# Kernel tuning notes

Measured on AMD Instinct MI355X. Metric: run time of the kernel, lower is better.

The kernel has to match this reference:

```python
"""Hybrid diffusion / flow-matching backbone: 4 interleaved layers over latent tokens with an un-noised context prefix.

Layer i uses token mixer (i mod 2): 0 -> chunked gMLP spatial gating unit, 1 -> bidirectional S5 diagonal SSM.
Every token mixer is followed by a dense SwiGLU FFN. Every sub-layer is pre-normalised with RMSNorm and modulated
adaLN-style (shift, scale, gate) from SiLU(c) for latent tokens and from SiLU(c_ctx) for context tokens, using the
same per-layer linear map. Context tokens pass through the same layer weights and read only context tokens; latent
S5 scans start from the final context scan state of their own direction.

Inputs:  x (BATCH, SEQ, D_MODEL), c (BATCH, D_MODEL), ctx (BATCH, CTX_LEN, D_MODEL), c_ctx (D_MODEL,), weights.
Output:  latent stream (BATCH, SEQ, D_MODEL) after the final RMSNorm.
"""
import math
import jax
import jax.numpy as jnp
from jax import lax

D_MODEL = 2048
BATCH = 2
SEQ = 8192
DEPTH = 4

GRID_W = 64
CTX_LEN = 256
N_MIXERS = 2
CHUNK = 128
GM_WIDTH = 2 * D_MODEL
GM_HEADS = 16
GM_HEAD_DIM = GM_WIDTH // GM_HEADS
S5_WIDTH = D_MODEL
S5_GROUP = 16
S5_GROUPS = S5_WIDTH // S5_GROUP
S5_STATE = 64
FFN_HIDDEN = -(-8 * D_MODEL // (3 * 256)) * 256
N_GM_LAYERS = (DEPTH + 1) // 2
N_S5_LAYERS = DEPTH // 2
EPS = 1e-6


def rmsnorm(x, g):
    xf = x.astype(jnp.float32)
    y = xf * lax.rsqrt(jnp.mean(xf * xf, axis=-1, keepdims=True) + EPS)
    return (y * g.astype(jnp.float32)).astype(x.dtype)


def layernorm(x, g, b):
    xf = x.astype(jnp.float32)
    mu = jnp.mean(xf, axis=-1, keepdims=True)
    xc = xf - mu
    var = jnp.mean(xc * xc, axis=-1, keepdims=True)
    y = xc * lax.rsqrt(var + EPS) * g.astype(jnp.float32) + b.astype(jnp.float32)
    return y.astype(x.dtype)


def adaln(cond, w, b):
    m = jax.nn.silu(cond) @ w + b
    return jnp.split(m, 6, axis=-1)


def modulate(h, shift, scale):
    return h * (1 + scale) + shift


def sincos_2d(L):
    """Fixed 2D sin-cos absolute embedding of the latent grid, (L, D_MODEL)."""
    rows = L // GRID_W
    r, col = jnp.meshgrid(jnp.arange(rows, dtype=jnp.float32),
                          jnp.arange(GRID_W, dtype=jnp.float32), indexing='ij')
    r = r.reshape(-1)
    col = col.reshape(-1)
    q = D_MODEL // 4
    omega = 1.0 / (10000.0 ** (jnp.arange(q, dtype=jnp.float32) / q))

    def emb(p):
        ang = p[:, None] * omega[None, :]
        return jnp.concatenate([jnp.sin(ang), jnp.cos(ang)], axis=-1)

    return jnp.concatenate([emb(r), emb(col)], axis=-1)


def swiglu(h, w1, w3, w2):
    return (jax.nn.silu(h @ w1) * (h @ w3)) @ w2


def gmlp_mixer(h, w_in, ln_g, ln_b, w_s, b_s, w_out):
    """Chunked spatial gating unit: u * (W_s v + b), W_s per head group over CHUNK positions (bidirectional)."""
    bsz, L, _ = h.shape
    z = jax.nn.gelu(h @ w_in)
    u, v = jnp.split(z, 2, axis=-1)
    v = layernorm(v, ln_g, ln_b)
    n_chunks = L // CHUNK
    vc = v.reshape(bsz, n_chunks, CHUNK, GM_HEADS, GM_HEAD_DIM)
    s = jnp.einsum('hij,bcjhd->bcihd', w_s, vc) + b_s.T[None, None, :, :, None]
    return (u * s.reshape(bsz, L, GM_WIDTH)) @ w_out


def s5_discretize(a_re, a_im, log_dt, b_re, b_im):
    """Zero-order hold: A_bar = exp(dt A), B_bar = (A_bar - 1) / A * B. Per-group step size."""
    A = lax.complex(a_re.astype(jnp.float32), a_im.astype(jnp.float32))
    dt = jnp.exp(log_dt.astype(jnp.float32))[:, None]
    dtA = A * dt
    a_bar = jnp.exp(dtA)
    Bm = lax.complex(b_re.astype(jnp.float32), b_im.astype(jnp.float32))
    b_bar = ((a_bar - 1) / A)[..., None] * Bm
    return (dtA, a_bar, b_bar)


def _linrec_combine(e1, e2):
    a1, b1 = e1
    a2, b2 = e2
    return a1 * a2, a2 * b1 + b2


def s5_scan(u, h0, dtA, a_bar, b_bar, c_re, c_im, emit):
    """One-direction S5 scan. u (B, L, G, Q) float32, h0 (B, G, P) complex64.
    Associative scan over positions within CHUNK-sized blocks, state carried between blocks.
    Returns (Re(C h) of shape (B, L, G, Q) or None, final state (B, G, P))."""
    bsz, L = u.shape[0], u.shape[1]
    n_chunks = L // CHUNK
    uc = jnp.moveaxis(u.reshape(bsz, n_chunks, CHUNK, S5_GROUPS, S5_GROUP), 1, 0)
    decay = jnp.exp(jnp.arange(1, CHUNK + 1, dtype=jnp.float32)[:, None, None] * dtA)
    br, bi = jnp.real(b_bar), jnp.imag(b_bar)
    cr, ci = c_re.astype(jnp.float32), c_im.astype(jnp.float32)

    def body(h, uk):
        bu = lax.complex(jnp.einsum('gpq,btgq->btgp', br, uk),
                         jnp.einsum('gpq,btgq->btgp', bi, uk))
        a = jnp.broadcast_to(a_bar, bu.shape)
        _, hs = lax.associative_scan(_linrec_combine, (a, bu), axis=1)
        hs = hs + decay * h[:, None]
        y = (jnp.einsum('gqp,btgp->btgq', cr, jnp.real(hs))
             - jnp.einsum('gqp,btgp->btgq', ci, jnp.imag(hs))) if emit else None
        return hs[:, -1], y

    h_final, ys = lax.scan(body, h0, uc)
    y = jnp.moveaxis(ys, 0, 1).reshape(bsz, L, S5_GROUPS, S5_GROUP) if emit else None
    return y, h_final


def s5_readout(y_fwd, y_bwd, u, d, w_glu, dtype):
    """Sum of directions + D*u, then GELU and full GLU output projection."""
    y = y_fwd + y_bwd + u * d.astype(jnp.float32).reshape(S5_GROUPS, S5_GROUP)
    z = jax.nn.gelu(y.reshape(y.shape[0], y.shape[1], S5_WIDTH)).astype(dtype)
    a, g = jnp.split(z @ w_glu, 2, axis=-1)
    return a * jax.nn.sigmoid(g)


def s5_mixer(hl, hc, w_in, a_re, a_im, log_dt, b_re, b_im, c_re, c_im, d, w_glu, ctx_out):
    """Bidirectional S5 over context (alone) and latent (initialised from context final states).
    hl (B, L, D), hc (B, CTX_LEN, D). Per-direction params indexed [0]=forward, [1]=backward."""
    dirs = [s5_discretize(a_re[k], a_im[k], log_dt[k], b_re[k], b_im[k]) + (c_re[k], c_im[k])
            for k in range(2)]

    def proj(h):
        return (h @ w_in).astype(jnp.float32).reshape(h.shape[0], h.shape[1], S5_GROUPS, S5_GROUP)

    uc = proj(hc)
    ul = proj(hl)
    h0 = jnp.zeros((hc.shape[0], S5_GROUPS, S5_STATE), jnp.complex64)
    y_cf, h_cf = s5_scan(uc, h0, *dirs[0], ctx_out)
    y_cb, h_cb = s5_scan(uc[:, ::-1], h0, *dirs[1], ctx_out)
    y_lf, _ = s5_scan(ul, h_cf, *dirs[0], True)
    y_lb, _ = s5_scan(ul[:, ::-1], h_cb, *dirs[1], True)
    out_l = s5_readout(y_lf, y_lb[:, ::-1], ul, d, w_glu, hl.dtype)
    out_c = s5_readout(y_cf, y_cb[:, ::-1], uc, d, w_glu, hc.dtype) if ctx_out else None
    return out_l, out_c


def setup_inputs(seed: int = 0) -> dict:
    key = jax.random.key(seed)
    ks = jax.random.split(key, 32)
    f32 = jnp.float32
    D, F, EA, EB = D_MODEL, FFN_HIDDEN, GM_WIDTH, S5_WIDTH
    G, P, Q = S5_GROUPS, S5_STATE, S5_GROUP
    nrm = lambda k, shape, s: jax.random.normal(k, shape, f32) * s
    a_im = jnp.broadcast_to(math.pi * jnp.arange(P, dtype=f32), (N_S5_LAYERS, 2, G, P))
    return {
        "x": nrm(ks[0], (BATCH, SEQ, D), 1.0),
        "c": nrm(ks[1], (BATCH, D), 1.0),
        "ctx": nrm(ks[2], (BATCH, CTX_LEN, D), 1.0),
        "c_ctx": nrm(ks[3], (D,), 1.0),
        "ada_w": nrm(ks[4], (DEPTH, D, 6 * D), 0.5 * D ** -0.5),
        "ada_b": nrm(ks[5], (DEPTH, 6 * D), 0.01),
        "norm1_g": 1.0 + nrm(ks[6], (DEPTH, D), 0.02),
        "norm2_g": 1.0 + nrm(ks[7], (DEPTH, D), 0.02),
        "ffn_w1": nrm(ks[8], (DEPTH, D, F), D ** -0.5),
        "ffn_w3": nrm(ks[9], (DEPTH, D, F), D ** -0.5),
        "ffn_w2": nrm(ks[10], (DEPTH, F, D), F ** -0.5),
        "gm_w_in": nrm(ks[11], (N_GM_LAYERS, D, 2 * EA), D ** -0.5),
        "gm_ln_g": 1.0 + nrm(ks[12], (N_GM_LAYERS, EA), 0.02),
        "gm_ln_b": nrm(ks[13], (N_GM_LAYERS, EA), 0.02),
        "gm_w_s": nrm(ks[14], (N_GM_LAYERS, GM_HEADS, CHUNK, CHUNK), CHUNK ** -0.5),
        "gm_b_s": 1.0 + nrm(ks[15], (N_GM_LAYERS, GM_HEADS, CHUNK), 0.1),
        "gm_w_out": nrm(ks[16], (N_GM_LAYERS, EA, D), EA ** -0.5),
        "s5_w_in": nrm(ks[17], (N_S5_LAYERS, D, EB), D ** -0.5),
        "s5_a_re": -0.5 * jnp.exp(nrm(ks[18], (N_S5_LAYERS, 2, G, P), 0.05)),
        "s5_a_im": a_im,
        "s5_log_dt": jax.random.uniform(ks[19], (N_S5_LAYERS, 2, G), f32,
                                        math.log(1e-3), math.log(1e-1)),
        "s5_b_re": nrm(ks[20], (N_S5_LAYERS, 2, G, P, Q), (2 * Q) ** -0.5),
        "s5_b_im": nrm(ks[21], (N_S5_LAYERS, 2, G, P, Q), (2 * Q) ** -0.5),
        "s5_c_re": nrm(ks[22], (N_S5_LAYERS, 2, G, Q, P), P ** -0.5),
        "s5_c_im": nrm(ks[23], (N_S5_LAYERS, 2, G, Q, P), P ** -0.5),
        "s5_d": nrm(ks[24], (N_S5_LAYERS, EB), 1.0),
        "s5_w_glu": nrm(ks[25], (N_S5_LAYERS, EB, 2 * D), EB ** -0.5),
        "final_g": 1.0 + nrm(ks[26], (D,), 0.02),
    }


def reference(x, c, ctx, c_ctx, ada_w, ada_b, norm1_g, norm2_g, ffn_w1, ffn_w3, ffn_w2,
              gm_w_in, gm_ln_g, gm_ln_b, gm_w_s, gm_b_s, gm_w_out,
              s5_w_in, s5_a_re, s5_a_im, s5_log_dt, s5_b_re, s5_b_im, s5_c_re, s5_c_im, s5_d, s5_w_glu,
              final_g):
    L = x.shape[1]
    h = x + sincos_2d(L).astype(x.dtype)[None]
    hc = ctx
    s5_layers = [i for i in range(DEPTH) if i % N_MIXERS == 1]
    last_s5 = s5_layers[-1] if s5_layers else -1
    cond_l = c[:, None, :]
    cond_c = c_ctx[None, None, :]
    for i in range(DEPTH):
        ctx_read = i <= last_s5
        ctx_carry = i < last_s5
        j = i // N_MIXERS
        sh1, sc1, g1, sh2, sc2, g2 = adaln(cond_l, ada_w[i], ada_b[i])
        hin = modulate(rmsnorm(h, norm1_g[i]), sh1, sc1)
        if ctx_read:
            csh1, csc1, cg1, csh2, csc2, cg2 = adaln(cond_c, ada_w[i], ada_b[i])
            cin = modulate(rmsnorm(hc, norm1_g[i]), csh1, csc1)
        if i % N_MIXERS == 0:
            gm = (gm_w_in[j], gm_ln_g[j], gm_ln_b[j], gm_w_s[j], gm_b_s[j], gm_w_out[j])
            h = h + g1 * gmlp_mixer(hin, *gm)
            if ctx_carry:
                hc = hc + cg1 * gmlp_mixer(cin, *gm)
        else:
            out_l, out_c = s5_mixer(hin, cin, s5_w_in[j], s5_a_re[j], s5_a_im[j], s5_log_dt[j],
                                    s5_b_re[j], s5_b_im[j], s5_c_re[j], s5_c_im[j], s5_d[j],
                                    s5_w_glu[j], ctx_carry)
            h = h + g1 * out_l
            if ctx_carry:
                hc = hc + cg1 * out_c
        h = h + g2 * swiglu(modulate(rmsnorm(h, norm2_g[i]), sh2, sc2), ffn_w1[i], ffn_w3[i], ffn_w2[i])
        if ctx_carry:
            hc = hc + cg2 * swiglu(modulate(rmsnorm(hc, norm2_g[i]), csh2, csc2),
                                   ffn_w1[i], ffn_w3[i], ffn_w2[i])
    return rmsnorm(h, final_g)
```

## Files before the change

### kernel.hip

```cpp
#include <hip/hip_runtime.h>
#include <cstdio>
#include <cstdint>
namespace pg8 {
#define PG8_LAS __attribute__((address_space(3)))
typedef unsigned short bf16_t;
typedef short bf16x8 __attribute__((ext_vector_type(8)));
typedef float f32x4 __attribute__((ext_vector_type(4)));
typedef unsigned u32x4 __attribute__((ext_vector_type(4)));
constexpr int BM = 256, BK = 64, HALF = 128, HTB = HALF * BK * 2  , STAGE_BYTES = 8 * HTB, NXCD = 8, WGM = 8;

__host__ __device__ __forceinline__ int lds_byte(int r, int c) { const int st = (r >> 4) * 2 + (c >> 5), rr = r & 15, cc = c & 31, ob = rr * 64 + cc * 2; return st * 1024 + (ob ^ (((ob >> 9) & 1) << 5)); }
__host__ __device__ __forceinline__ void stage_rc(int b, int& R, int& C) { const int st = b / 1024, sb = b % 1024, swz = sb ^ (((sb >> 9) & 1) << 5); R = (st >> 1) * 16 + swz / 64; C = (st & 1) * 32 + (swz % 64) / 2; }
__host__ __device__ __forceinline__ int perm32(int rho) { const int n = rho >> 4, i = rho & 15; return 8 * (i >> 2) + 4 * n + (i & 3); }

struct Unit { int pm, pn; int koff; };
struct Gemm { const bf16_t* A; const bf16_t* Bt; int M, N, K; int lda, ldb; };

struct StaticOrder {
    int nM, nN, nwg, G, c;
    __host__ __device__ void init(int M, int N, int G_, int c_) { nM = M / BM; nN = N / BM; nwg = nM * nN; G = G_; c = c_; }
    __host__ __device__ bool next(int i, Unit& u) const {
        const long L = (long)i * G + c; if (L >= nwg) return false;
        int wgid = (int)L; { const int q = nwg / NXCD, r = nwg % NXCD, xcd = wgid % NXCD, off = wgid / NXCD; wgid = (xcd < r ? xcd * (q + 1) : r * (q + 1) + (xcd - r) * q) + off; }
        const int nig = WGM * nN, gid = wgid / nig, fm = gid * WGM, gsz = (nM - fm) < WGM ? (nM - fm) : WGM;
        u.pm = fm + ((wgid % nig) % gsz); u.pn = (wgid % nig) / gsz; u.koff = 0; return true;
    }
    __device__ __forceinline__ void a_ready(const Unit&) const {}
    __device__ __forceinline__ void done(const Unit&) const {}
};

__device__ __forceinline__ unsigned cvt_pk_bf16(float lo, float hi) { unsigned r; asm volatile("v_cvt_pk_bf16_f32 %0, %1, %2" : "=v"(r) : "v"(lo), "v"(hi)); return r; }
typedef float f32x2 __attribute__((ext_vector_type(2)));
__device__ __forceinline__ f32x2 gelu_pk(f32x2 v) {
    const f32x2 av = __builtin_elementwise_abs(v), d = av * 0.2316418882f + 1.0f;
    f32x2 t; t.x = __builtin_amdgcn_rcpf(d.x); t.y = __builtin_amdgcn_rcpf(d.y);
    f32x2 q = t * 0.5307027145f + (-0.7265760135f); q = q * t + 0.7107068705f; q = q * t + (-0.142248368f); q = q * t + 0.127414796f; q = q * t;
    const f32x2 s = (v * v) * (-0.72134752044f);
    f32x2 e; e.x = __builtin_amdgcn_exp2f(s.x); e.y = __builtin_amdgcn_exp2f(s.y);
    const f32x2 m = v * (q * e), r = v - m;
    f32x2 o; o.x = v.x < 0.f ? m.x : r.x; o.y = v.y < 0.f ? m.y : r.y; return o;
}


__device__ __forceinline__ float sigmoid_f(float x) { return __builtin_amdgcn_rcpf(1.0f + __builtin_amdgcn_exp2f(-1.44269504f * x)); }
__device__ __forceinline__ float silu_f(float x) { return x * sigmoid_f(x); }
__device__ __forceinline__ float gelu_tanh_f(float x) { const float u = x * (1.0f + 0.044715f * x * x); return x * __builtin_amdgcn_rcpf(1.0f + __builtin_amdgcn_exp2f(-2.30220820f * u)); }
__device__ __forceinline__ int row_set(int pm) { return pm < 32 ? 0 : (pm < 64 ? 1 : 2); }

struct EpiPlainBf16 {
    static constexpr bool PERM = true, AFTER_DRAIN = false;
    bf16_t* O; int ldc;
    __device__ __forceinline__ void operator()(const f32x4 (&acc)[2][2][4][2], const Unit& u, int wr, int wc, int fr, int fq) const {
        const int row0 = u.pm * BM + wr * 64 + fr, col0 = u.pn * BM + wc * 32 + 8 * fq;
#pragma unroll
        for (int ai = 0; ai < 2; ++ai)
#pragma unroll
            for (int m = 0; m < 4; ++m) { bf16_t* rowp = O + (size_t)(row0 + ai * HALF + m * 16) * ldc + col0;
#pragma unroll
                for (int bj = 0; bj < 2; ++bj) { const f32x4 v0 = acc[ai][bj][m][0], v1 = acc[ai][bj][m][1];
                    u32x4 w; w.x = cvt_pk_bf16(v0[0], v0[1]); w.y = cvt_pk_bf16(v0[2], v0[3]); w.z = cvt_pk_bf16(v1[0], v1[1]); w.w = cvt_pk_bf16(v1[2], v1[3]);
                    *(u32x4*)(rowp + bj * HALF) = w; } }
    }
};
struct EpiG1 {
    static constexpr bool PERM = true, AFTER_DRAIN = false;
    bf16_t* U; bf16_t* V; float* vstat;
    __device__ __forceinline__ void operator()(const f32x4 (&acc)[2][2][4][2], const Unit& u, int wr, int wc, int fr, int fq) const {
        const bool isv = u.pn >= 16;
        const int row0 = u.pm * BM + wr * 64 + fr, col0 = (u.pn & 15) * BM + wc * 32 + 8 * fq;
        bf16_t* base = isv ? V : U;
#pragma unroll
        for (int ai = 0; ai < 2; ++ai)
#pragma unroll
            for (int m = 0; m < 4; ++m) { const int row = row0 + ai * HALF + m * 16; bf16_t* rowp = base + (size_t)row * 4096 + col0; float s = 0.f, ss = 0.f;
#pragma unroll
                for (int bj = 0; bj < 2; ++bj) { f32x4 v0 = acc[ai][bj][m][0], v1 = acc[ai][bj][m][1];
#pragma unroll
                    for (int e = 0; e < 4; ++e) { v0[e] = gelu_tanh_f(v0[e]); v1[e] = gelu_tanh_f(v1[e]); s += v0[e] + v1[e]; ss += v0[e] * v0[e] + v1[e] * v1[e]; }
                    u32x4 w; w.x = cvt_pk_bf16(v0[0], v0[1]); w.y = cvt_pk_bf16(v0[2], v0[3]); w.z = cvt_pk_bf16(v1[0], v1[1]); w.w = cvt_pk_bf16(v1[2], v1[3]);
                    *(u32x4*)(rowp + bj * HALF) = w; }
                if (isv) { s += __shfl_xor(s, 16); s += __shfl_xor(s, 32); ss += __shfl_xor(ss, 16); ss += __shfl_xor(ss, 32);
                    if (fq == 0) { f32x2 o; o.x = s; o.y = ss; *(f32x2*)(vstat + ((size_t)row * 64 + (u.pn - 16) * 4 + wc) * 2) = o; } } }
    }
};
typedef _Float16 h16x8 __attribute__((ext_vector_type(8)));
struct EpiResid {
    static constexpr bool PERM = true, AFTER_DRAIN = false;
    _Float16* H; const float* gate; int dry;
    __device__ __forceinline__ void operator()(const f32x4 (&acc)[2][2][4][2], const Unit& u, int wr, int wc, int fr, int fq) const {
        if (dry) return;
        const int row0 = u.pm * BM + wr * 64 + fr, col0 = u.pn * BM + wc * 32 + 8 * fq;
        const float* g = gate + row_set(u.pm) * (6 * 2048) + col0;
        f32x4 gv[2][2];
#pragma unroll
        for (int bj = 0; bj < 2; ++bj)
#pragma unroll
            for (int n = 0; n < 2; ++n) gv[bj][n] = *(const f32x4*)(g + bj * HALF + n * 4);
#pragma unroll
        for (int ai = 0; ai < 2; ++ai)
#pragma unroll
            for (int m = 0; m < 4; ++m) { _Float16* rowp = H + (size_t)(row0 + ai * HALF + m * 16) * 2048 + col0;
#pragma unroll
                for (int bj = 0; bj < 2; ++bj) { h16x8* p = (h16x8*)(rowp + bj * HALF); h16x8 hv = *p;
#pragma unroll
                    for (int e = 0; e < 4; ++e) { hv[e] = (_Float16)((float)hv[e] + gv[bj][0][e] * acc[ai][bj][m][0][e]); hv[4 + e] = (_Float16)((float)hv[4 + e] + gv[bj][1][e] * acc[ai][bj][m][1][e]); }
                    *p = hv; } }
    }
};
struct EpiSwiGLU {
    static constexpr bool PERM = true, AFTER_DRAIN = false;
    bf16_t* O;
    __device__ __forceinline__ void operator()(const f32x4 (&acc)[2][2][4][2], const Unit& u, int wr, int wc, int fr, int fq) const {
        const int row0 = u.pm * BM + wr * 64 + fr, col0 = u.pn * HALF + wc * 32 + 8 * fq;
#pragma unroll
        for (int ai = 0; ai < 2; ++ai)
#pragma unroll
            for (int m = 0; m < 4; ++m) { bf16_t* rowp = O + (size_t)(row0 + ai * HALF + m * 16) * 5632 + col0;
                f32x4 a0 = acc[ai][0][m][0], a1 = acc[ai][0][m][1]; const f32x4 b0 = acc[ai][1][m][0], b1 = acc[ai][1][m][1];
#pragma unroll
                for (int e = 0; e < 4; ++e) { a0[e] = silu_f(a0[e]) * b0[e]; a1[e] = silu_f(a1[e]) * b1[e]; }
                u32x4 w; w.x = cvt_pk_bf16(a0[0], a0[1]); w.y = cvt_pk_bf16(a0[2], a0[3]); w.z = cvt_pk_bf16(a1[0], a1[1]); w.w = cvt_pk_bf16(a1[2], a1[3]);
                *(u32x4*)rowp = w; }
    }
};
struct EpiGluResid {
    static constexpr bool PERM = true, AFTER_DRAIN = false;
    _Float16* H; const float* gate; int dry;
    __device__ __forceinline__ void operator()(const f32x4 (&acc)[2][2][4][2], const Unit& u, int wr, int wc, int fr, int fq) const {
        if (dry) return;
        const int row0 = u.pm * BM + wr * 64 + fr, col0 = u.pn * HALF + wc * 32 + 8 * fq;
        const float* g = gate + row_set(u.pm) * (6 * 2048) + col0;
        f32x4 gv[2];
#pragma unroll
        for (int n = 0; n < 2; ++n) gv[n] = *(const f32x4*)(g + n * 4);
#pragma unroll
        for (int ai = 0; ai < 2; ++ai)
#pragma unroll
            for (int m = 0; m < 4; ++m) { h16x8* p = (h16x8*)(H + (size_t)(row0 + ai * HALF + m * 16) * 2048 + col0); h16x8 hv = *p;
#pragma unroll
                for (int n = 0; n < 2; ++n) { const f32x4 a = acc[ai][0][m][n], gg = acc[ai][1][m][n];
#pragma unroll
                    for (int e = 0; e < 4; ++e) hv[4 * n + e] = (_Float16)((float)hv[4 * n + e] + gv[n][e] * a[e] * sigmoid_f(gg[e])); }
                *p = hv; }
    }
};

struct GroupOrder {
    int G, c;
    __host__ __device__ void init(int G_, int c_) { G = G_; c = c_; }
    __host__ __device__ bool next(int i, Unit& u) const { const int L = i * G + c; if (L >= 512) return false; u.pm = L; u.pn = L >> 2; u.koff = 0; return true; }
    __device__ __forceinline__ void a_ready(const Unit&) const {}
    __device__ __forceinline__ void done(const Unit&) const {}
};
struct EpiS5In {
    static constexpr bool PERM = true, AFTER_DRAIN = false;
    bf16_t* XL; bf16_t* XC;
    __device__ __forceinline__ void operator()(const f32x4 (&acc)[2][2][4][2], const Unit& u, int wr, int wc, int fr, int fq) const {
        const int row0 = u.pm * BM + wr * 64 + fr;
#pragma unroll
        for (int ai = 0; ai < 2; ++ai)
#pragma unroll
// ... 585 lines not shown
    }
}
__device__ __forceinline__ void s5_combine_phase(const Args& a, int sl, int vcu, int G) {
    PHASE_IDS; const int gw = vcu * NWAVES + wave, ngw = G * NWAVES;
    const float* YF = (const float*)(a.ws + WS_YF); const float* YB = (const float*)(a.ws + WS_YB); const bf16* U = (const bf16*)(a.ws + WS_SU); bf16* Z = (bf16*)(a.ws + WS_SZ);
    const GAS f32x4* dp = (const GAS f32x4*)(a.in[I_SD] + sl * D) + lane;
    for (int row = gw; row < M; row += ngw) {
        const GAS f32x4* yf = (const GAS f32x4*)(YF + (size_t)row * D) + lane; const GAS f32x4* yb = (const GAS f32x4*)(YB + (size_t)row * D) + lane;
        const GAS v2u* up = (const GAS v2u*)(U + (size_t)row * D) + lane; GAS v2u* zp = (GAS v2u*)(Z + (size_t)row * D) + lane;
#pragma unroll
        for (int j = 0; j < 8; ++j) { const f32x4 f = yf[64 * j], bk = yb[64 * j], dd = dp[64 * j]; const v2u uu = up[64 * j];
            f32x4 u4; u4.x = __builtin_bit_cast(float, uu.x << 16); u4.y = __builtin_bit_cast(float, uu.x & 0xffff0000u); u4.z = __builtin_bit_cast(float, uu.y << 16); u4.w = __builtin_bit_cast(float, uu.y & 0xffff0000u);
            const f32x4 y = f + bk + u4 * dd;
            v2u o; o.x = pk2(pg8::gelu_tanh_f(y.x), pg8::gelu_tanh_f(y.y)); o.y = pk2(pg8::gelu_tanh_f(y.z), pg8::gelu_tanh_f(y.w)); zp[64 * j] = o; }
    }
}

__device__ __forceinline__ f32x2 cmul(f32x2 a, f32x2 b) { f32x2 r; r.x = a.x * b.x - a.y * b.y; r.y = a.x * b.y + a.y * b.x; return r; }
__device__ __forceinline__ void s5_precompute(const Args& a, LAS unsigned char* lds, int wg, int nwg) {
    PHASE_IDS;
    LAS f32x2* apw = (LAS f32x2*)lds;
    LAS f32x2* bbl = apw + 2 * 17 * 64;
    LAS f32x2* ccl = bbl + 2 * 64 * 16;
    LAS float* ktab = (LAS float*)(ccl + 2 * 16 * 64);
    for (int item = wg; item < 2 * SG; item += nwg) {
        const int sl = item >> 7, g = item & 127;
        if (tid < 128) { const int d = tid >> 6, p = tid & 63, pg = (sl * 2 + d) * SG + g, i = pg * SP + p;
            const float dt = expf(a.in[I_SLDT][pg]), are = a.in[I_SARE][i], aim = a.in[I_SAIM][i];
            for (int l = 0; l <= 16; ++l) { const float e = expf((float)l * (dt * are)), th = (float)l * (dt * aim); f32x2 o; o.x = e * cosf(th); o.y = e * sinf(th); apw[(d * 17 + l) * 64 + p] = o; }
            const f32x2 ab = apw[(d * 17 + 1) * 64 + p];
            const float nr = ab.x - 1.0f, ni = ab.y, den = 1.0f / (are * are + aim * aim);
            f32x2 coef; coef.x = (nr * are + ni * aim) * den; coef.y = (ni * are - nr * aim) * den;
            for (int q = 0; q < SQ; ++q) { f32x2 bq; bq.x = a.in[I_SBRE][(size_t)i * SQ + q]; bq.y = a.in[I_SBIM][(size_t)i * SQ + q]; bbl[(d * 64 + p) * 16 + q] = cmul(coef, bq); }
            ((f32x2*)(a.ws + WS_A16))[i] = apw[(d * 17 + 16) * 64 + p]; }
        for (int e = tid; e < 2 * 16 * 64; e += NTHR) { const int d = e >> 10, q = (e >> 6) & 15, p = e & 63; const size_t ci = ((size_t)((sl * 2 + d) * SG + g) * SQ + q) * SP + p;
            f32x2 o; o.x = a.in[I_SCRE][ci]; o.y = a.in[I_SCIM][ci]; ccl[e] = o; }
        __syncthreads();
        for (int o = tid; o < 8192; o += NTHR) { const int d = o >> 12, l = (o >> 8) & 15, q = (o >> 4) & 15, qp = o & 15; float acc = 0.f;
            for (int p = 0; p < 64; ++p) { const f32x2 ca = cmul(ccl[(d * 16 + q) * 64 + p], apw[(d * 17 + l) * 64 + p]), bb = bbl[(d * 64 + p) * 16 + qp]; acc += ca.x * bb.x - ca.y * bb.y; }
            ktab[o] = acc; }
        __syncthreads();
        bf16* MoutT = (bf16*)(a.ws + WS_MOUTT) + (size_t)(sl * SG + g) * 256 * 512;
        bf16* M2T = (bf16*)(a.ws + WS_M2T) + (size_t)(sl * SG + g) * 256 * 256;
        for (int ch = tid; ch < 256 * 64; ch += NTHR) { const int n = ch >> 6, jj = ch & 63, t = n >> 4, q = n & 15; float v[8];
            if (jj < 32) { const int s = jj >> 1, q0 = 8 * (jj & 1);
#pragma unroll
                for (int e = 0; e < 8; ++e) { const int qp = q0 + e;
                    v[e] = s < t ? ktab[((0 * 16 + (t - s)) * 16 + q) * 16 + qp] : (s > t ? ktab[((1 * 16 + (s - t)) * 16 + q) * 16 + qp]
                         : ktab[(0 * 16 * 16 + q) * 16 + qp] + ktab[((16) * 16 + q) * 16 + qp] + (q == qp ? a.in[I_SD][sl * D + 16 * g + q] : 0.f)); }
            } else { const int j2 = jj - 32, d = j2 >> 4, p0 = (j2 & 15) * 4, ex = d == 0 ? t + 1 : 16 - t;
#pragma unroll
                for (int pp = 0; pp < 4; ++pp) { const f32x2 ca = cmul(ccl[(d * 16 + q) * 64 + p0 + pp], apw[(d * 17 + ex) * 64 + p0 + pp]); v[2 * pp] = ca.x; v[2 * pp + 1] = -ca.y; } }
            v4u w; w.x = pk2(v[0], v[1]); w.y = pk2(v[2], v[3]); w.z = pk2(v[4], v[5]); w.w = pk2(v[6], v[7]);
            *(GAS v4u*)(MoutT + (size_t)n * 512 + 8 * jj) = w; }
        for (int ch = tid; ch < 256 * 32; ch += NTHR) { const int n = ch >> 5, jj = ch & 31, d = n >> 7, p = (n & 127) >> 1, im = n & 1, s = jj >> 1, q0 = 8 * (jj & 1), ex = d == 0 ? 15 - s : s; float v[8];
            const f32x2 ap = apw[(d * 17 + ex) * 64 + p];
#pragma unroll
            for (int e = 0; e < 8; ++e) { const f32x2 r = cmul(ap, bbl[(d * 64 + p) * 16 + q0 + e]); v[e] = im ? r.y : r.x; }
            v4u w; w.x = pk2(v[0], v[1]); w.y = pk2(v[2], v[3]); w.z = pk2(v[4], v[5]); w.w = pk2(v[6], v[7]);
            *(GAS v4u*)(M2T + (size_t)n * 256 + 8 * jj) = w; }
        __syncthreads();
    }
}
template <bool OUT> __device__ __forceinline__ void s5_ctx_gemm(const Args& a, int sl, int wg, int nwg) {
    PHASE_IDS;
    constexpr int K = OUT ? 512 : 256;
    const int r = lane & 31, hh = lane >> 5;
    for (int g = wg; g < SG; g += nwg) {
        const GAS bf16x8* ap = (const GAS bf16x8*)((const bf16*)(a.ws + WS_XC) + (size_t)(g * 32 + r) * 512 + 8 * hh);
        const bf16* Bt = OUT ? (const bf16*)(a.ws + WS_MOUTT) + (size_t)(sl * SG + g) * 256 * 512 : (const bf16*)(a.ws + WS_M2T) + (size_t)(sl * SG + g) * 256 * 256;
        const GAS bf16x8* bp = (const GAS bf16x8*)(Bt + (size_t)(32 * wave + r) * K + 8 * hh);
        f32x16 acc;
#pragma unroll
        for (int i = 0; i < 16; ++i) acc[i] = 0.f;
#pragma unroll 8
        for (int ks = 0; ks < K / 16; ++ks) acc = __builtin_amdgcn_mfma_f32_32x32x16_bf16(ap[2 * ks], bp[2 * ks], acc, 0, 0, 0);
        const int n = 32 * wave + r;
#pragma unroll
        for (int i = 0; i < 16; ++i) { const int c = (i & 3) + 8 * (i >> 2) + 4 * hh;
            if (OUT) { const int t = n >> 4, q = n & 15; ((GAS bf16*)(a.ws + WS_Z))[(size_t)(ML + 16 * c + t) * D + 16 * g + q] = (bf16)f2bf(pg8::gelu_tanh_f(acc[i])); }
            else ((GAS bf16*)(a.ws + WS_SC))[(size_t)(g * 32 + c) * 256 + n] = (bf16)f2bf(acc[i]); }
    }
}
__device__ __forceinline__ void s5_carry_phase(const Args& a, int sl, int wg, int nwg) {
    PHASE_IDS;
    if (wave >= 2) return;
    for (int item = wg * 2 + wave; item < 2 * 2 * SG; item += nwg * 2) {
        const int b = item & 1, d = (item >> 1) & 1, g = item >> 2;
        const f32x2 a16 = ((const f32x2*)(a.ws + WS_A16))[(size_t)((sl * 2 + d) * SG + g) * SP + lane];
        const GAS unsigned* SLw = (const GAS unsigned*)(a.ws + WS_SL) + (size_t)(g * 1024 + b * 512) * 128 + d * 64 + lane;
        const GAS unsigned* SCw = (const GAS unsigned*)(a.ws + WS_SC) + (size_t)(g * 32 + b * 16) * 128 + d * 64 + lane;
        GAS unsigned* XLw = (GAS unsigned*)(a.ws + WS_XL) + (size_t)(g * 1024 + b * 512) * 256 + 128 + d * 64 + lane;
        GAS unsigned* XCw = (GAS unsigned*)(a.ws + WS_XC) + (size_t)(g * 32 + b * 16) * 256 + 128 + d * 64 + lane;
        float hr = 0.f, hi = 0.f;
        unsigned b0[16], b1[16], b2[16];
#define S5_CIDX(bi, j) ((bi) == 0 ? (d ? 15 - (j) : (j)) : (d ? 511 - (((bi) - 1) * 16 + (j)) : ((bi) - 1) * 16 + (j)))
#define S5_LOAD(bi, arr) do { _Pragma("unroll") for (int j = 0; j < 16; ++j) { const int ci = S5_CIDX(bi, j); arr[j] = (bi) == 0 ? SCw[(size_t)ci * 128] : SLw[(size_t)ci * 128]; } } while (0)
#define S5_PROC(bi, arr) do { _Pragma("unroll") for (int j = 0; j < 16; ++j) { const int ci = S5_CIDX(bi, j); const unsigned hw = pk2(hr, hi); \
            if ((bi) == 0) XCw[(size_t)ci * 256] = hw; else XLw[(size_t)ci * 256] = hw; \
            const float sr = __builtin_bit_cast(float, arr[j] << 16), si = __builtin_bit_cast(float, arr[j] & 0xffff0000u); \
            const float nr = a16.x * hr - a16.y * hi + sr, ni = a16.x * hi + a16.y * hr + si; hr = nr; hi = ni; } } while (0)
        S5_LOAD(0, b0); S5_LOAD(1, b1); S5_LOAD(2, b2);
#pragma unroll 1
        for (int it = 0; it < 11; ++it) { const int bi = 3 * it;
            S5_PROC(bi, b0);     if (bi + 3 < 33) S5_LOAD(bi + 3, b0);
            S5_PROC(bi + 1, b1); if (bi + 4 < 33) S5_LOAD(bi + 4, b1);
            S5_PROC(bi + 2, b2); if (bi + 5 < 33) S5_LOAD(bi + 5, b2);
        }
#undef S5_CIDX
#undef S5_LOAD
#undef S5_PROC
    }
}

__device__ __forceinline__ void probe_flush(const Args& a, int vcu, int G) {
    PHASE_IDS; const int gt = vcu * NTHR + tid, ngt = G * NTHR;
    const GAS f32x4* p1 = (const GAS f32x4*)a.in[I_W1]; const GAS f32x4* p3 = (const GAS f32x4*)a.in[I_W3];
    f32x4 s = {0.f, 0.f, 0.f, 0.f};
    const int n4 = 4 * 2048 * 5632 / 4;
#pragma unroll 8
    for (int i = gt; i < n4; i += ngt) { s += p1[i]; s += p3[i]; }
    if (s.x + s.y + s.z + s.w == 1.2345e30f) ((float*)(a.ws + WS_CTL))[1000 + (tid & 7)] = s.x;
    __syncthreads();
}

#ifndef GEMM_ALIGN
#define GEMM_ALIGN true
#endif
#ifndef GEMM_SP2
#define GEMM_SP2 true
#endif
#ifndef MK_ONE_LAUNCH
#define MK_ONE_LAUNCH 1
#endif
constexpr int N_PHASES = 2 + 2 * 16;

__global__ void __launch_bounds__(NTHR, 2) fwd_kernel(Args args) {
    extern __shared__ __attribute__((aligned(16))) unsigned char lds_raw[];
    LAS unsigned char* lds = (LAS unsigned char*)lds_raw;
    const int tid = threadIdx.x;
    const int G = gridDim.x, bx = blockIdx.x;
    const int vcu = (G % 8 == 0) ? (bx % 8) * (G / 8) + bx / 8 : bx;
    unsigned char* ws = args.ws;
    volatile LAS unsigned* MISC = (volatile LAS unsigned*)(lds + MISC_OFF);
    for (int u = tid; u < (LDS_BYTES - LDSCTL_OFF) / 4; u += NTHR) ((LAS unsigned*)(lds + LDSCTL_OFF))[u] = 0u;
    __syncthreads();
    const int lo = args.ph_lo, hi = args.ph_hi;
    XcdBarrier bar; bar.bar = (unsigned*)(ws + WS_CTL) + CW_BAR; bar.x = 0; bar.st = nullptr;
    if (hi - lo > 1) bar = xcd_barrier_post((unsigned*)(ws + WS_CTL) + CW_BAR, MISC + 8);
#define RUN(k) (lo <= (k) && (k) < hi)
#ifndef PROBE_MASK
#define PROBE_MASK 0
#endif
#define REP(kind) for (int rep = 0, nrep = 1 + ((PROBE_MASK >> (kind)) & 1); rep < nrep; ++rep)
#ifndef PROBE_WET
#define PROBE_WET 0
#endif
#define GATE(p) ((PROBE_WET && rep) ? (const float*)(ws + WS_CTL + 512 * 1024) : (p))
#define DRY (PROBE_WET ? 0 : rep)
#ifndef PROBE_FLUSH
#define PROBE_FLUSH 0
#endif
#define REPSYNC() do { if (rep + 1 < nrep) { __syncthreads(); if (PROBE_FLUSH == 1) probe_flush(args, vcu, G); } else if (PROBE_FLUSH == 2) { __syncthreads(); probe_flush(args, vcu, G); } } while (0)
#define SEAM(k) do { if (RUN(k) && RUN((k) + 1)) { xcd_barrier(bar); if ((PROBE_MASK >> 12) & 1) xcd_barrier(bar); } } while (0)
    _Float16* H = (_Float16*)(ws + WS_H); pg8::bf16_t* XN = (pg8::bf16_t*)(ws + WS_XN);
    const float* MOD = (const float*)(ws + WS_MOD);

#ifndef NO_PRO
    if (RUN(0)) REP(0) {
        adaln_items(args, lds, vcu, G);
        transpose_items(args, lds, vcu, G);
        small_prologue(args, vcu, G);
#if !S5_NAIVE
        __syncthreads();
        s5_precompute(args, lds, vcu, G);
#endif
        REPSYNC();
    }
#endif
    SEAM(0);
    if (RUN(1)) REP(1) norm_phase<true>(args, args.in[I_N1G], MOD, 0, vcu, G);
    SEAM(1);

#ifdef UNROLL_LP
#pragma unroll
#else
#pragma unroll 1
#endif
    for (int lp = 0; lp < 2; ++lp) {
        const int pb = 2 + lp * 16;
        {
            const int layer = 2 * lp; const float* modl = MOD + (size_t)layer * 3 * 12288;
            if (RUN(pb + 0)) { REP(2) {
                pg8::Gemm g{XN, (const pg8::bf16_t*)(ws + WS_WGIN) + (size_t)lp * 8192 * 2048, M, 8192, D}; pg8::StaticOrder S; S.init(M, 8192, G, bx);
                pg8::EpiG1 E{(pg8::bf16_t*)(ws + WS_ZU), (pg8::bf16_t*)(ws + WS_ZV), (float*)(ws + WS_VSTAT)};
                pg8::gemm_phase<pg8::EpiG1, pg8::StaticOrder, GEMM_ALIGN, GEMM_SP2>(lds + RING_OFF, g, S, E);
                REPSYNC(); }
            }
            SEAM(pb + 0);
            #ifndef NO_SGU
            if (RUN(pb + 1)) REP(3) sgu_phase(args, lp, lds, bx, G, rep);
#endif
            SEAM(pb + 1);
            if (RUN(pb + 2)) { REP(4) {
                pg8::Gemm g{(const pg8::bf16_t*)(ws + WS_ZU), (const pg8::bf16_t*)(ws + WS_WGOUT) + (size_t)lp * 2048 * 4096, ML, D, EA}; pg8::StaticOrder S; S.init(ML, D, G, bx);
                pg8::EpiResid E{H, GATE(modl + 2 * D), DRY};
                pg8::gemm_phase<pg8::EpiResid, pg8::StaticOrder, GEMM_ALIGN, GEMM_SP2>(lds + RING_OFF, g, S, E);
                __syncthreads();
                pg8::Gemm gc{(const pg8::bf16_t*)(ws + WS_ZU), (const pg8::bf16_t*)(ws + WS_WGOUT) + (size_t)lp * 2048 * 4096, M, D, 512, EA, EA}; pg8::SliceOrder SS; SS.init(G, bx, 8, 512);
                pg8::EpiSlab ES{(float*)(ws + WS_SLAB), 1024};
                pg8::gemm_phase<pg8::EpiSlab, pg8::SliceOrder, GEMM_ALIGN, GEMM_SP2>(lds + RING_OFF, gc, SS, ES);
                REPSYNC(); }
            }
            SEAM(pb + 2);
            if (RUN(pb + 3)) REP(1) norm_phase<false>(args, args.in[I_N2G] + layer * D, modl, 1, vcu, G, rep ? 0 : 8, modl + 2 * 12288 + 2 * D);
            SEAM(pb + 3);
            if (RUN(pb + 4)) { REP(5) {
                pg8::Gemm g{XN, (const pg8::bf16_t*)(ws + WS_WF13) + (size_t)layer * 11264 * 2048, M, 2 * FF, D}; pg8::StaticOrder S; S.init(M, 2 * FF, G, bx);
                pg8::EpiSwiGLU E{(pg8::bf16_t*)(ws + WS_HID)};
                pg8::gemm_phase<pg8::EpiSwiGLU, pg8::StaticOrder, GEMM_ALIGN, GEMM_SP2>(lds + RING_OFF, g, S, E);
                REPSYNC(); }
            }
            SEAM(pb + 4);
            if (RUN(pb + 5)) { REP(6) {
                pg8::Gemm g{(const pg8::bf16_t*)(ws + WS_HID), (const pg8::bf16_t*)(ws + WS_WF2) + (size_t)layer * 2048 * 5632, ML, D, FF}; pg8::StaticOrder S; S.init(ML, D, G, bx);
                pg8::EpiResid E{H, GATE(modl + 5 * D), DRY};
                pg8::gemm_phase<pg8::EpiResid, pg8::StaticOrder, GEMM_ALIGN, GEMM_SP2>(lds + RING_OFF, g, S, E);
                if (true) { __syncthreads();
                pg8::Gemm gc{(const pg8::bf16_t*)(ws + WS_HID), (const pg8::bf16_t*)(ws + WS_WF2) + (size_t)layer * 2048 * 5632, M, D, 512, FF, FF}; pg8::SliceOrder SS; SS.init(G, bx, 11, 512);
                pg8::EpiSlab ES{(float*)(ws + WS_SLAB), 1024};
                pg8::gemm_phase<pg8::EpiSlab, pg8::SliceOrder, GEMM_ALIGN, GEMM_SP2>(lds + RING_OFF, gc, SS, ES); }
                REPSYNC(); }
            }
            SEAM(pb + 5);
            if (RUN(pb + 6)) REP(1) norm_phase<false>(args, args.in[I_N1G] + (layer + 1) * D, modl + 3 * 12288, 0, vcu, G, rep ? 0 : 11, modl + 2 * 12288 + 5 * D);
            SEAM(pb + 6);
        }
        {
            const int layer = 2 * lp + 1; const float* modl = MOD + (size_t)layer * 3 * 12288; const int ps = pb + 7;
            const int Mrows = lp == 0 ? M : ML;
#if S5_NAIVE
            if (RUN(ps + 0)) {
                pg8::Gemm g{XN, (const pg8::bf16_t*)(ws + WS_WSIN) + (size_t)lp * 2048 * 2048, M, D, D}; pg8::StaticOrder S; S.init(M, D, G, bx);
                pg8::EpiPlainBf16 E{(pg8::bf16_t*)(ws + WS_SU), D};
                pg8::gemm_phase<pg8::EpiPlainBf16, pg8::StaticOrder, GEMM_ALIGN, GEMM_SP2>(lds + RING_OFF, g, S, E);
            }
            SEAM(ps + 0);
            if (RUN(ps + 1)) s5_naive_phase(args, lp, bx, G);
            SEAM(ps + 1);
            if (RUN(ps + 2)) s5_combine_phase(args, lp, vcu, G);
            SEAM(ps + 2);
            SEAM(ps + 3);
#else
            if (RUN(ps + 0)) { REP(7) {
                pg8::Gemm g{XN, (const pg8::bf16_t*)(ws + WS_WSIN) + (size_t)lp * 2048 * 2048, M, D, D}; pg8::StaticOrder S; S.init(M, D, G, bx);
                pg8::EpiS5In E{(pg8::bf16_t*)(ws + WS_XL), (pg8::bf16_t*)(ws + WS_XC)};
                pg8::gemm_phase<pg8::EpiS5In, pg8::StaticOrder, GEMM_ALIGN, GEMM_SP2>(lds + RING_OFF, g, S, E);
                REPSYNC(); }
            }
            SEAM(ps + 0);
            if (RUN(ps + 1)) { REP(8) {
                pg8::Gemm g{(const pg8::bf16_t*)(ws + WS_XL), (const pg8::bf16_t*)(ws + WS_M2T) + (size_t)lp * SG * 256 * 256, SG * 1024, 256, 256, 512}; pg8::GroupOrder S; S.init(G, vcu);
                pg8::EpiS5State E{(pg8::bf16_t*)(ws + WS_SL)};
                pg8::gemm_phase<pg8::EpiS5State, pg8::GroupOrder, GEMM_ALIGN, GEMM_SP2>(lds + RING_OFF, g, S, E);
                s5_ctx_gemm<false>(args, lp, vcu, G);
                REPSYNC(); }
            }
            SEAM(ps + 1);
            if (RUN(ps + 2)) REP(9) s5_carry_phase(args, lp, bx, G);
            SEAM(ps + 2);
            if (RUN(ps + 3)) { REP(10) {
                pg8::Gemm g{(const pg8::bf16_t*)(ws + WS_XL), (const pg8::bf16_t*)(ws + WS_MOUTT) + (size_t)lp * SG * 256 * 512, SG * 1024, 256, 512, 512}; pg8::GroupOrder S; S.init(G, vcu);
                pg8::EpiS5Out E{(pg8::bf16_t*)(ws + WS_Z)};
                pg8::gemm_phase<pg8::EpiS5Out, pg8::GroupOrder, GEMM_ALIGN, GEMM_SP2>(lds + RING_OFF, g, S, E);
                s5_ctx_gemm<true>(args, lp, vcu, G);
                REPSYNC(); }
            }
            SEAM(ps + 3);
#endif
            if (RUN(ps + 4)) { REP(11) {
                pg8::Gemm g{(const pg8::bf16_t*)(ws + WS_Z), (const pg8::bf16_t*)(ws + WS_WGLU) + (size_t)lp * 4096 * 2048, Mrows, 2 * D, D}; pg8::StaticOrder S; S.init(Mrows, 2 * D, G, bx);
                pg8::EpiGluResid E{H, GATE(modl + 2 * D), DRY};
                pg8::gemm_phase<pg8::EpiGluResid, pg8::StaticOrder, GEMM_ALIGN, GEMM_SP2>(lds + RING_OFF, g, S, E);
                REPSYNC(); }
            }
            SEAM(ps + 4);
            if (RUN(ps + 5)) REP(1) norm_phase<false>(args, args.in[I_N2G] + layer * D, modl, 1, vcu, G, 0, nullptr, Mrows);
            SEAM(ps + 5);
            if (RUN(ps + 6)) { REP(5) {
                pg8::Gemm g{XN, (const pg8::bf16_t*)(ws + WS_WF13) + (size_t)layer * 11264 * 2048, Mrows, 2 * FF, D}; pg8::StaticOrder S; S.init(Mrows, 2 * FF, G, bx);
                pg8::EpiSwiGLU E{(pg8::bf16_t*)(ws + WS_HID)};
                pg8::gemm_phase<pg8::EpiSwiGLU, pg8::StaticOrder, GEMM_ALIGN, GEMM_SP2>(lds + RING_OFF, g, S, E);
                REPSYNC(); }
            }
            SEAM(ps + 6);
            if (RUN(ps + 7)) { REP(6) {
                pg8::Gemm g{(const pg8::bf16_t*)(ws + WS_HID), (const pg8::bf16_t*)(ws + WS_WF2) + (size_t)layer * 2048 * 5632, ML, D, FF}; pg8::StaticOrder S; S.init(ML, D, G, bx);
                pg8::EpiResid E{H, GATE(modl + 5 * D), DRY};
                pg8::gemm_phase<pg8::EpiResid, pg8::StaticOrder, GEMM_ALIGN, GEMM_SP2>(lds + RING_OFF, g, S, E);
                if (lp == 0) { __syncthreads();
                pg8::Gemm gc{(const pg8::bf16_t*)(ws + WS_HID), (const pg8::bf16_t*)(ws + WS_WF2) + (size_t)layer * 2048 * 5632, M, D, 512, FF, FF}; pg8::SliceOrder SS; SS.init(G, bx, 11, 512);
                pg8::EpiSlab ES{(float*)(ws + WS_SLAB), 1024};
                pg8::gemm_phase<pg8::EpiSlab, pg8::SliceOrder, GEMM_ALIGN, GEMM_SP2>(lds + RING_OFF, gc, SS, ES); }
                REPSYNC(); }
            }
            SEAM(ps + 7);
            if (RUN(ps + 8)) {
                REP(1) if (lp == 0) norm_phase<false>(args, args.in[I_N1G] + (layer + 1) * D, modl + 3 * 12288, 0, vcu, G, rep ? 0 : 11, modl + 2 * 12288 + 5 * D);
                else final_phase(args, vcu, G);
            }
            SEAM(ps + 8);
        }
    }
#undef RUN
#undef SEAM
}

extern "C" void kernel_launch(void* const* d_in, const int* in_sizes, int n_in, void* d_out, int out_size, void* d_ws, size_t ws_size, hipStream_t stream) {
    static int grid = 0;
    if (grid == 0) {
        if (n_in != 28 || in_sizes[0] != ML * D || out_size != ML * D || ws_size < WS_END) {
            fprintf(stderr, "kernel_launch: unexpected problem (n_in %d, in0 %d, out %d, ws %zu, need ws >= %zu); nothing launched\n", n_in, n_in > 0 ? in_sizes[0] : -1, out_size, ws_size, (size_t)WS_END); grid = -1; return; }
        int dev = 0, cus = 0, per_cu = 0;
        if (hipGetDevice(&dev) != hipSuccess || hipDeviceGetAttribute(&cus, hipDeviceAttributeMultiprocessorCount, dev) != hipSuccess) { fprintf(stderr, "kernel_launch: device query failed\n"); grid = -1; return; }
        if (hipFuncSetAttribute((const void*)fwd_kernel, hipFuncAttributeMaxDynamicSharedMemorySize, LDS_BYTES) != hipSuccess) { fprintf(stderr, "kernel_launch: hipFuncSetAttribute failed\n"); grid = -1; return; }
        if (hipOccupancyMaxActiveBlocksPerMultiprocessor(&per_cu, (const void*)fwd_kernel, NTHR, LDS_BYTES) != hipSuccess || per_cu < 1) {
            fprintf(stderr, "kernel_launch: occupancy query reports %d workgroups per CU\n", per_cu); }
        (void)hipGetLastError();
        grid = cus;
    }
    if (grid < 0) return;
    if (hipMemsetAsync((char*)d_ws + WS_CTL, 0, CTL_ZERO_BYTES, stream) != hipSuccess) { fprintf(stderr, "kernel_launch: memset failed\n"); return; }
    Args a{};
    for (int i = 0; i < 28; ++i) a.in[i] = (const float*)d_in[i];
    a.out = (float*)d_out; a.ws = (unsigned char*)d_ws;
#if MK_ONE_LAUNCH
    a.ph_lo = 0; a.ph_hi = N_PHASES;
    hipLaunchKernelGGL(fwd_kernel, dim3(grid), dim3(NTHR), LDS_BYTES, stream, a);
#else
    for (int p = 0; p < N_PHASES; ++p) { a.ph_lo = p; a.ph_hi = p + 1; hipLaunchKernelGGL(fwd_kernel, dim3(grid), dim3(NTHR), LDS_BYTES, stream, a); }
#endif
    const hipError_t le = hipPeekAtLastError();
    if (le != hipSuccess) fprintf(stderr, "kernel_launch: launch failed: %s\n", hipGetErrorName(le));
}
```

Measured before the change: 7.925 ms.

## Parallelise S5 carry scan across waves and use polynomial packed GELU

The S5 carry phase changes from two waves each scanning a full 512-step sequence serially to all waves each scanning a 64-step segment. Segment end states are exchanged through LDS and combined with a power of the diagonal transition, then each segment is rescanned from its correct start state. This shortens the serial dependency chain but adds a second pass, block-wide barriers and more register pressure (64 preloaded words). Separately, the GELU in the gMLP input epilogue is replaced by a clamped odd polynomial evaluated on packed float pairs, and the row statistics are skipped for the U half. The polynomial is an approximation that may differ slightly from the tanh form.

```diff
diff --git a/kernel.hip b/kernel.hip
--- a/kernel.hip
+++ b/kernel.hip
@@ -45,6 +45,13 @@
 __device__ __forceinline__ float sigmoid_f(float x) { return __builtin_amdgcn_rcpf(1.0f + __builtin_amdgcn_exp2f(-1.44269504f * x)); }
 __device__ __forceinline__ float silu_f(float x) { return x * sigmoid_f(x); }
 __device__ __forceinline__ float gelu_tanh_f(float x) { const float u = x * (1.0f + 0.044715f * x * x); return x * __builtin_amdgcn_rcpf(1.0f + __builtin_amdgcn_exp2f(-2.30220820f * u)); }
+__device__ __forceinline__ f32x2 gelu_tanh_pk(f32x2 x) {
+    f32x2 xc; xc.x = __builtin_amdgcn_fmed3f(x.x, -3.6f, 3.6f); xc.y = __builtin_amdgcn_fmed3f(x.y, -3.6f, 3.6f);
+    const f32x2 z = xc * 0.277777778f, z2 = z * z;
+    f32x2 p = z2 * (-0.707277966f) + 3.50913538f;
+    p = p * z2 + (-7.72999719f); p = p * z2 + 10.1716655f; p = p * z2 + (-9.14213848f); p = p * z2 + 6.07337743f; p = p * z2 + (-3.11094742f); p = p * z2 + 1.43606059f;
+    return x * (p * z + 0.5f);
+}
 __device__ __forceinline__ int row_set(int pm) { return pm < 32 ? 0 : (pm < 64 ? 1 : 2); }
 
 struct EpiPlainBf16 {
@@ -75,8 +82,11 @@
             for (int m = 0; m < 4; ++m) { const int row = row0 + ai * HALF + m * 16; bf16_t* rowp = base + (size_t)row * 4096 + col0; float s = 0.f, ss = 0.f;
 #pragma unroll
                 for (int bj = 0; bj < 2; ++bj) { f32x4 v0 = acc[ai][bj][m][0], v1 = acc[ai][bj][m][1];
-#pragma unroll
-                    for (int e = 0; e < 4; ++e) { v0[e] = gelu_tanh_f(v0[e]); v1[e] = gelu_tanh_f(v1[e]); s += v0[e] + v1[e]; ss += v0[e] * v0[e] + v1[e] * v1[e]; }
+                    { const f32x2 a0 = gelu_tanh_pk((f32x2){v0[0], v0[1]}), a1 = gelu_tanh_pk((f32x2){v0[2], v0[3]}), a2 = gelu_tanh_pk((f32x2){v1[0], v1[1]}), a3 = gelu_tanh_pk((f32x2){v1[2], v1[3]});
+                      v0 = (f32x4){a0.x, a0.y, a1.x, a1.y}; v1 = (f32x4){a2.x, a2.y, a3.x, a3.y}; }
+                    if (isv) {
+#pragma unroll
+                        for (int e = 0; e < 4; ++e) { s += v0[e] + v1[e]; ss += v0[e] * v0[e] + v1[e] * v1[e]; } }
                     u32x4 w; w.x = cvt_pk_bf16(v0[0], v0[1]); w.y = cvt_pk_bf16(v0[2], v0[3]); w.z = cvt_pk_bf16(v1[0], v1[1]); w.w = cvt_pk_bf16(v1[2], v1[3]);
                     *(u32x4*)(rowp + bj * HALF) = w; }
                 if (isv) { s += __shfl_xor(s, 16); s += __shfl_xor(s, 32); ss += __shfl_xor(ss, 16); ss += __shfl_xor(ss, 32);
@@ -828,37 +838,54 @@
             else ((GAS bf16*)(a.ws + WS_SC))[(size_t)(g * 32 + c) * 256 + n] = (bf16)f2bf(acc[i]); }
     }
 }
-__device__ __forceinline__ void s5_carry_phase(const Args& a, int sl, int wg, int nwg) {
+__device__ __forceinline__ void s5_carry_phase(const Args& a, int sl, LAS unsigned char* lds, int wg, int nwg) {
     PHASE_IDS;
-    if (wave >= 2) return;
-    for (int item = wg * 2 + wave; item < 2 * 2 * SG; item += nwg * 2) {
+    LAS f32x2* EX = (LAS f32x2*)lds;
+    const int seg = wave;
+    for (int item = wg; item < 2 * 2 * SG; item += nwg) {
         const int b = item & 1, d = (item >> 1) & 1, g = item >> 2;
         const f32x2 a16 = ((const f32x2*)(a.ws + WS_A16))[(size_t)((sl * 2 + d) * SG + g) * SP + lane];
-        const GAS unsigned* SLw = (const GAS unsigned*)(a.ws + WS_SL) + (size_t)(g * 1024 + b * 512) * 128 + d * 64 + lane;
-        const GAS unsigned* SCw = (const GAS unsigned*)(a.ws + WS_SC) + (size_t)(g * 32 + b * 16) * 128 + d * 64 + lane;
-        GAS unsigned* XLw = (GAS unsigned*)(a.ws + WS_XL) + (size_t)(g * 1024 + b * 512) * 256 + 128 + d * 64 + lane;
-        GAS unsigned* XCw = (GAS unsigned*)(a.ws + WS_XC) + (size_t)(g * 32 + b * 16) * 256 + 128 + d * 64 + lane;
+        const int c0 = d ? 511 - seg * 64 : seg * 64;
+        const long sst = d ? -128 : 128, xst = d ? -256 : 256;
+        const GAS unsigned* sp = (const GAS unsigned*)(a.ws + WS_SL) + (size_t)(g * 1024 + b * 512 + c0) * 128 + d * 64 + lane;
+        GAS unsigned* xp = (GAS unsigned*)(a.ws + WS_XL) + (size_t)(g * 1024 + b * 512 + c0) * 256 + 128 + d * 64 + lane;
+        unsigned sw[64];
+#pragma unroll
+        for (int j = 0; j < 64; ++j) { sw[j] = *sp; sp += sst; asm volatile("" : "+v"(sp)); }
         float hr = 0.f, hi = 0.f;
-        unsigned b0[16], b1[16], b2[16];
-#define S5_CIDX(bi, j) ((bi) == 0 ? (d ? 15 - (j) : (j)) : (d ? 511 - (((bi) - 1) * 16 + (j)) : ((bi) - 1) * 16 + (j)))
-#define S5_LOAD(bi, arr) do { _Pragma("unroll") for (int j = 0; j < 16; ++j) { const int ci = S5_CIDX(bi, j); arr[j] = (bi) == 0 ? SCw[(size_t)ci * 128] : SLw[(size_t)ci * 128]; } } while (0)
-#define S5_PROC(bi, arr) do { _Pragma("unroll") for (int j = 0; j < 16; ++j) { const int ci = S5_CIDX(bi, j); const unsigned hw = pk2(hr, hi); \
-            if ((bi) == 0) XCw[(size_t)ci * 256] = hw; else XLw[(size_t)ci * 256] = hw; \
-            const float sr = __builtin_bit_cast(float, arr[j] << 16), si = __builtin_bit_cast(float, arr[j] & 0xffff0000u); \
-            const float nr = a16.x * hr - a16.y * hi + sr, ni = a16.x * hi + a16.y * hr + si; hr = nr; hi = ni; } } while (0)
-        S5_LOAD(0, b0); S5_LOAD(1, b1); S5_LOAD(2, b2);
-#pragma unroll 1
-        for (int it = 0; it < 11; ++it) { const int bi = 3 * it;
-            S5_PROC(bi, b0);     if (bi + 3 < 33) S5_LOAD(bi + 3, b0);
-            S5_PROC(bi + 1, b1); if (bi + 4 < 33) S5_LOAD(bi + 4, b1);
-            S5_PROC(bi + 2, b2); if (bi + 5 < 33) S5_LOAD(bi + 5, b2);
+#define S5_STEP(word) do { const float sr = __builtin_bit_cast(float, (word) << 16), si = __builtin_bit_cast(float, (word) & 0xffff0000u); \
+            const float nr = a16.x * hr - a16.y * hi + sr, ni = a16.x * hi + a16.y * hr + si; hr = nr; hi = ni; } while (0)
+        if (seg == 0) {
+            const int cc0 = d ? 15 : 0;
+            const GAS unsigned* cp = (const GAS unsigned*)(a.ws + WS_SC) + (size_t)(g * 32 + b * 16 + cc0) * 128 + d * 64 + lane;
+            GAS unsigned* xcp = (GAS unsigned*)(a.ws + WS_XC) + (size_t)(g * 32 + b * 16 + cc0) * 256 + 128 + d * 64 + lane;
+            unsigned cw[16];
+#pragma unroll
+            for (int j = 0; j < 16; ++j) { cw[j] = *cp; cp += sst; asm volatile("" : "+v"(cp)); }
+#pragma unroll
+            for (int j = 0; j < 16; ++j) { *xcp = pk2(hr, hi); xcp += xst; asm volatile("" : "+v"(xcp)); S5_STEP(cw[j]); }
+#pragma unroll
+            for (int j = 0; j < 64; ++j) { *xp = pk2(hr, hi); xp += xst; asm volatile("" : "+v"(xp)); S5_STEP(sw[j]); }
+        } else {
+#pragma unroll
+            for (int j = 0; j < 64; ++j) S5_STEP(sw[j]);
         }
-#undef S5_CIDX
-#undef S5_LOAD
-#undef S5_PROC
-    }
-}
-
+        { f32x2 o; o.x = hr; o.y = hi; EX[seg * 64 + lane] = o; }
+        __syncthreads();
+        if (seg != 0) {
+            f32x2 P = a16;
+#pragma unroll
+            for (int q = 0; q < 6; ++q) P = cmul(P, P);
+            f32x2 F = EX[lane];
+            for (int k = 1; k < seg; ++k) { const f32x2 E = EX[k * 64 + lane]; const f32x2 pf = cmul(P, F); F.x = pf.x + E.x; F.y = pf.y + E.y; }
+            hr = F.x; hi = F.y;
+#pragma unroll
+            for (int j = 0; j < 64; ++j) { *xp = pk2(hr, hi); xp += xst; asm volatile("" : "+v"(xp)); S5_STEP(sw[j]); }
+        }
+#undef S5_STEP
+        __syncthreads();
+    }
+}
 __device__ __forceinline__ void probe_flush(const Args& a, int vcu, int G) {
     PHASE_IDS; const int gt = vcu * NTHR + tid, ngt = G * NTHR;
     const GAS f32x4* p1 = (const GAS f32x4*)a.in[I_W1]; const GAS f32x4* p3 = (const GAS f32x4*)a.in[I_W3];
@@ -1013,7 +1040,7 @@
                 REPSYNC(); }
             }
             SEAM(ps + 1);
-            if (RUN(ps + 2)) REP(9) s5_carry_phase(args, lp, bx, G);
+            if (RUN(ps + 2)) REP(9) s5_carry_phase(args, lp, lds, bx, G);
             SEAM(ps + 2);
             if (RUN(ps + 3)) { REP(10) {
                 pg8::Gemm g{(const pg8::bf16_t*)(ws + WS_XL), (const pg8::bf16_t*)(ws + WS_MOUTT) + (size_t)lp * SG * 256 * 512, SG * 1024, 256, 512, 512}; pg8::GroupOrder S; S.init(G, vcu);
```

New measurement: 7.891 ms. No clear change (-0.4%).
